# Kernel optimization log

Measured on AMD Instinct MI355X. Metric: run time of the kernel, lower is better.

## Reference

```python
"""Hybrid decoder layer: parallel head groups of multi-head latent attention (MLA,
DeepSeek-V3 style, decoupled rotary key) and forgetting attention (FoX), both
widened Mamba-block style with a SiLU gate path, one combined input projection,
one output projection, sandwich RMSNorm around the single mixer sub-layer.

Inputs:
  x          (BATCH, SEQ, D_MODEL) float32   residual stream
  positions  (BATCH, SEQ) int32              token positions (rotary in MLA heads)
  per-layer parameters stacked on a leading DEPTH axis.
Output:
  (BATCH, SEQ, D_MODEL)
"""
import jax, jax.numpy as jnp
from jax import lax
import numpy as np

D_MODEL = 2048
BATCH = 4
SEQ = 4096
DEPTH = 1

Q_BLOCK = 128
HEAD_WIDTH = 128
MLA_HEADS = (D_MODEL // 2) // HEAD_WIDTH
MLA_NOPE_DIM = 128
MLA_ROPE_DIM = 64
MLA_V_DIM = 128
MLA_QK_DIM = MLA_NOPE_DIM + MLA_ROPE_DIM
MLA_Q_RANK = 768
MLA_KV_RANK = 512
MLA_WIDTH = MLA_HEADS * MLA_V_DIM
FOX_HEADS = (D_MODEL // 2) // HEAD_WIDTH
FOX_HEAD_DIM = HEAD_WIDTH
FOX_WIDTH = FOX_HEADS * FOX_HEAD_DIM
D_MIX = MLA_WIDTH + FOX_WIDTH
ROPE_THETA = 10000.0
NORM_EPS = 1e-6
IN_SPLITS = (MLA_Q_RANK, MLA_KV_RANK, MLA_ROPE_DIM, MLA_WIDTH,
             FOX_WIDTH, FOX_WIDTH, FOX_WIDTH, FOX_HEADS, FOX_WIDTH)
D_IN = (MLA_Q_RANK + MLA_KV_RANK + MLA_ROPE_DIM + MLA_WIDTH
        + 4 * FOX_WIDTH + FOX_HEADS)


def _rms_norm(x, g):
    xf = x.astype(jnp.float32)
    y = xf * lax.rsqrt(jnp.mean(xf * xf, axis=-1, keepdims=True) + NORM_EPS)
    return (y * g.astype(jnp.float32)).astype(x.dtype)


def _rope_angles(positions, dim):
    inv_freq = ROPE_THETA ** (-jnp.arange(0, dim, 2, dtype=jnp.float32) / dim)
    ang = positions.astype(jnp.float32)[..., None] * inv_freq
    return jnp.cos(ang), jnp.sin(ang)


def _apply_rope(x, cos, sin):
    xf = x.astype(jnp.float32)
    half = xf.shape[-1] // 2
    x1, x2 = xf[..., :half], xf[..., half:]
    out = jnp.concatenate([x1 * cos - x2 * sin, x2 * cos + x1 * sin], axis=-1)
    return out.astype(x.dtype)


def _causal_block_sweep(score_fn, v):
    """Causal softmax attention over 128-query blocks.
    score_fn(start) -> float32 logits (B, H, Q_BLOCK, S); v: (B, S, H, dv).
    Returns (B, S, H*dv)."""
    b, seq = v.shape[0], v.shape[1]
    n_blocks = seq // Q_BLOCK
    key_pos = jnp.arange(seq)

    def one_block(i):
        start = i * Q_BLOCK
        logits = score_fn(start)
        q_pos = start + jnp.arange(Q_BLOCK)
        logits = jnp.where(key_pos[None, :] <= q_pos[:, None], logits, -jnp.inf)
        p = jax.nn.softmax(logits, axis=-1).astype(v.dtype)
        return jnp.einsum('bhqs,bshd->bqhd', p, v)

    out = lax.map(one_block, jnp.arange(n_blocks))
    return out.transpose(1, 0, 2, 3, 4).reshape(b, seq, -1)


def _mla_branch(q_lat, kv_lat, k_rope_raw, g_q, w_uq, g_kv, w_ukv, cos, sin):
    b, s, _ = q_lat.shape
    q = (_rms_norm(q_lat, g_q) @ w_uq).reshape(b, s, MLA_HEADS, MLA_QK_DIM)
    q_nope = q[..., :MLA_NOPE_DIM]
    q_rope = _apply_rope(q[..., MLA_NOPE_DIM:], cos[:, :, None, :], sin[:, :, None, :])
    kv = (_rms_norm(kv_lat, g_kv) @ w_ukv).reshape(b, s, MLA_HEADS, MLA_NOPE_DIM + MLA_V_DIM)
    k_nope, v = kv[..., :MLA_NOPE_DIM], kv[..., MLA_NOPE_DIM:]
    k_rope = _apply_rope(k_rope_raw, cos, sin)
    scale = MLA_QK_DIM ** -0.5

    def score(start):
        qn = lax.dynamic_slice_in_dim(q_nope, start, Q_BLOCK, axis=1)
        qr = lax.dynamic_slice_in_dim(q_rope, start, Q_BLOCK, axis=1)
        s_nope = jnp.einsum('bqhd,bshd->bhqs', qn, k_nope, preferred_element_type=jnp.float32)
        s_rope = jnp.einsum('bqhr,bsr->bhqs', qr, k_rope, preferred_element_type=jnp.float32)
        return (s_nope + s_rope) * scale

    return _causal_block_sweep(score, v)


def _fox_branch(q, k, v, f_logit, b_forget):
    b, s, _ = q.shape
    q = q.reshape(b, s, FOX_HEADS, FOX_HEAD_DIM)
    k = k.reshape(b, s, FOX_HEADS, FOX_HEAD_DIM)
    v = v.reshape(b, s, FOX_HEADS, FOX_HEAD_DIM)
    log_f = jax.nn.log_sigmoid(f_logit.astype(jnp.float32) + b_forget.astype(jnp.float32))
    c = jnp.cumsum(log_f, axis=1).transpose(0, 2, 1)
    scale = FOX_HEAD_DIM ** -0.5

    def score(start):
        qb = lax.dynamic_slice_in_dim(q, start, Q_BLOCK, axis=1)
        cq = lax.dynamic_slice_in_dim(c, start, Q_BLOCK, axis=2)
        logits = jnp.einsum('bqhd,bshd->bhqs', qb, k, preferred_element_type=jnp.float32) * scale
        return logits + cq[:, :, :, None] - c[:, :, None, :]

    return _causal_block_sweep(score, v)


def _hybrid_layer(x, cos, sin, g_pre, w_in, g_q, w_uq, g_kv, w_ukv, b_forget, w_out, g_post):
    h = _rms_norm(x, g_pre)
    proj = h @ w_in
    split_points = np.cumsum(IN_SPLITS)[:-1].tolist()
    (q_lat, kv_lat, k_rope_raw, gate_mla,
     fq, fk, fv, f_logit, gate_fox) = jnp.split(proj, split_points, axis=-1)
    o_mla = _mla_branch(q_lat, kv_lat, k_rope_raw, g_q, w_uq, g_kv, w_ukv, cos, sin) * jax.nn.silu(gate_mla)
    o_fox = _fox_branch(fq, fk, fv, f_logit, b_forget) * jax.nn.silu(gate_fox)
    o = jnp.concatenate([o_mla, o_fox], axis=-1) @ w_out
    return x + _rms_norm(o, g_post)


def setup_inputs(seed: int = 0) -> dict:
    key = jax.random.key(seed)
    ks = jax.random.split(key, 12)
    f32 = jnp.float32
    x = jax.random.normal(ks[0], (BATCH, SEQ, D_MODEL), f32)
    offsets = jax.random.randint(ks[1], (BATCH, 1), 0, 1024, dtype=jnp.int32)
    positions = jnp.arange(SEQ, dtype=jnp.int32)[None, :] + offsets
    g_pre = 1.0 + 0.02 * jax.random.normal(ks[2], (DEPTH, D_MODEL), f32)
    w_in = jax.random.normal(ks[3], (DEPTH, D_MODEL, D_IN), f32) * D_MODEL ** -0.5
    g_q_latent = 1.0 + 0.02 * jax.random.normal(ks[4], (DEPTH, MLA_Q_RANK), f32)
    w_uq = jax.random.normal(ks[5], (DEPTH, MLA_Q_RANK, MLA_HEADS * MLA_QK_DIM), f32) * MLA_Q_RANK ** -0.5
    g_kv_latent = 1.0 + 0.02 * jax.random.normal(ks[6], (DEPTH, MLA_KV_RANK), f32)
    w_ukv = jax.random.normal(ks[7], (DEPTH, MLA_KV_RANK, MLA_HEADS * (MLA_NOPE_DIM + MLA_V_DIM)), f32) * MLA_KV_RANK ** -0.5
    b_forget = 3.0 + 0.1 * jax.random.normal(ks[8], (DEPTH, FOX_HEADS), f32)
    w_out = jax.random.normal(ks[9], (DEPTH, D_MIX, D_MODEL), f32) * D_MIX ** -0.5
    g_post = 1.0 + 0.02 * jax.random.normal(ks[10], (DEPTH, D_MODEL), f32)
    return {"x": x, "positions": positions, "g_pre": g_pre, "w_in": w_in,
            "g_q_latent": g_q_latent, "w_uq": w_uq, "g_kv_latent": g_kv_latent,
            "w_ukv": w_ukv, "b_forget": b_forget, "w_out": w_out, "g_post": g_post}


def reference(x, positions, g_pre, w_in, g_q_latent, w_uq, g_kv_latent, w_ukv, b_forget, w_out, g_post):
    cos, sin = _rope_angles(positions, MLA_ROPE_DIM)
    for l in range(DEPTH):
        x = _hybrid_layer(x, cos, sin, g_pre[l], w_in[l], g_q_latent[l], w_uq[l],
                          g_kv_latent[l], w_ukv[l], b_forget[l], w_out[l], g_post[l])
    return x
```

## Files before the change

kernel.hip:

```cpp
#include <hip/hip_runtime.h>
#include <hip/hip_cooperative_groups.h>
#include <cstdio>
#include <cstdint>
namespace cg = cooperative_groups;

#ifndef MK_N_LAUNCHES
#define MK_N_LAUNCHES 1
#endif

namespace pg8 {
#define PG8_LAS __attribute__((address_space(3)))
typedef unsigned short bf16_t;
typedef short bf16x8 __attribute__((ext_vector_type(8)));
typedef float f32x4 __attribute__((ext_vector_type(4)));
typedef unsigned u32x4 __attribute__((ext_vector_type(4)));
constexpr int BM = 256, BK = 64, HALF = 128, HTB = HALF * BK * 2, STAGE_BYTES = 8 * HTB, NXCD = 8, WGM = 8;

__host__ __device__ __forceinline__ int lds_byte(int r, int c) { const int st = (r >> 4) * 2 + (c >> 5), rr = r & 15, cc = c & 31, ob = rr * 64 + cc * 2; return st * 1024 + (ob ^ (((ob >> 9) & 1) << 5)); }
__host__ __device__ __forceinline__ void stage_rc(int b, int& R, int& C) { const int st = b / 1024, sb = b % 1024, swz = sb ^ (((sb >> 9) & 1) << 5); R = (st >> 1) * 16 + swz / 64; C = (st & 1) * 32 + (swz % 64) / 2; }
__host__ __device__ __forceinline__ int perm32(int rho) { const int n = rho >> 4, i = rho & 15; return 8 * (i >> 2) + 4 * n + (i & 3); }

struct Unit { int pm, pn; };
struct Gemm { const bf16_t* A; const bf16_t* Bt; int M, N, K; };

struct StaticOrder {
    int nM, nN, nwg, G, c;
    __host__ __device__ void init(int M, int N, int G_, int c_) { nM = M / BM; nN = N / BM; nwg = nM * nN; G = G_; c = c_; }
    __host__ __device__ bool next(int i, Unit& u) const {
        const long L = (long)i * G + c; if (L >= nwg) return false;
        int wgid = (int)L; { const int q = nwg / NXCD, r = nwg % NXCD, xcd = wgid % NXCD, off = wgid / NXCD; wgid = (xcd < r ? xcd * (q + 1) : r * (q + 1) + (xcd - r) * q) + off; }
        const int nig = WGM * nN, gid = wgid / nig, fm = gid * WGM, gsz = (nM - fm) < WGM ? (nM - fm) : WGM;
        u.pm = fm + ((wgid % nig) % gsz); u.pn = (wgid % nig) / gsz; return true;
    }
    __device__ __forceinline__ void a_ready(const Unit&) const {}
    __device__ __forceinline__ void done(const Unit&) const {}
};

__device__ __forceinline__ unsigned cvt_pk_bf16(float lo, float hi) { unsigned r; asm volatile("v_cvt_pk_bf16_f32 %0, %1, %2" : "=v"(r) : "v"(lo), "v"(hi)); return r; }

template <class Epi, class Sched, bool ALIGN_EPI = false, bool SP2 = false>
__device__ __forceinline__ void gemm_phase(PG8_LAS unsigned char* lds, const Gemm g, const Sched& S, const Epi& E) {
    const int tid = threadIdx.x, wid = __builtin_amdgcn_readfirstlane(tid >> 6), lane = tid & 63, wr = wid >> 2, wc = wid & 3, fr = lane & 15, fq = lane >> 4;
    const int K = g.K, nt = K / BK;
    unsigned voffA[2], voffB[2];
#pragma unroll
    for (int i = 0; i < 2; ++i) { int R, C; stage_rc(tid * 16 + i * 8192, R, C); const int Rb = Epi::PERM ? ((R & ~31) + perm32(R & 31)) : R;
        voffA[i] = (unsigned)(R * K + C) * 2u; voffB[i] = (unsigned)(Rb * K + C) * 2u; }
    const size_t kstep = (size_t)(BK * 2);
    const size_t hstep = (size_t)HALF * K * 2;
    const size_t tstep = 2 * hstep;
    const unsigned ldsw = (unsigned)wid * 1024u;
    const int aoff = lds_byte(wr * 64 + fr, fq * 8), boff = lds_byte(wc * 32 + fr, fq * 8);
#define PG8_SA(b, h) (((b) * 2 + (h)) * HTB)
#define PG8_SB(b, h) ((4 + (b) * 2 + (h)) * HTB)
#define PG8_STAGE(bufoff, gbase, voff) do { _Pragma("unroll") for (int _i = 0; _i < 2; ++_i) \
        __builtin_amdgcn_global_load_lds((const unsigned*)((const char*)(gbase) + (voff)[_i]), (PG8_LAS unsigned*)(lds + (bufoff) + ldsw + _i * 8192), 16, 0, 0); } while (0)
#define PG8_LDA(dst, b, h) do { _Pragma("unroll") for (int m = 0; m < 4; ++m) _Pragma("unroll") for (int k = 0; k < 2; ++k) dst[m][k] = *(const PG8_LAS bf16x8*)(lds + PG8_SA(b, h) + aoff + m * 2048 + k * 1024); } while (0)
#define PG8_LDB(dst, b, h) do { _Pragma("unroll") for (int n = 0; n < 2; ++n) _Pragma("unroll") for (int k = 0; k < 2; ++k) dst[n][k] = *(const PG8_LAS bf16x8*)(lds + PG8_SB(b, h) + boff + n * 2048 + k * 1024); } while (0)
#define PG8_MMA(ai, bj, At, Bt) do { __builtin_amdgcn_s_setprio(1); _Pragma("unroll") for (int m = 0; m < 4; ++m) _Pragma("unroll") for (int n = 0; n < 2; ++n) _Pragma("unroll") for (int k = 0; k < 2; ++k) \
        acc[ai][bj][m][n] = __builtin_amdgcn_mfma_f32_16x16x32_bf16(Bt[n][k], At[m][k], acc[ai][bj][m][n], 0, 0, 0); __builtin_amdgcn_s_setprio(0); } while (0)
#define PG8_WAIT_V(n) asm volatile("s_waitcnt vmcnt(" #n ")" ::: "memory")
#define PG8_WAIT_L(n) asm volatile("s_waitcnt lgkmcnt(" #n ")" ::: "memory")
#define PG8_BAR __builtin_amdgcn_s_barrier()
#define PG8_SCHED __builtin_amdgcn_sched_barrier(0)
    Unit cur, nxt; int ui = 0;
    if (!S.next(0, cur)) return;
    f32x4 acc[2][2][4][2];
#pragma unroll
    for (int a = 0; a < 2; ++a)
#pragma unroll
        for (int b = 0; b < 2; ++b)
#pragma unroll
            for (int m = 0; m < 4; ++m)
#pragma unroll
                for (int n = 0; n < 2; ++n) acc[a][b][m][n] = (f32x4){0.f, 0.f, 0.f, 0.f};
    bf16x8 At[4][2], B0[2][2], B1[2][2];
    const char* cA = (const char*)g.A + (size_t)cur.pm * tstep; const char* cB = (const char*)g.Bt + (size_t)cur.pn * tstep;
    S.a_ready(cur);
    if constexpr (SP2) {
        PG8_STAGE(PG8_SB(0, 0), cB, voffB); PG8_STAGE(PG8_SB(0, 1), cB + hstep, voffB); PG8_STAGE(PG8_SA(0, 0), cA, voffA); PG8_STAGE(PG8_SA(0, 1), cA + hstep, voffA);
        if (wr == 1) PG8_BAR;
        PG8_WAIT_V(2); PG8_BAR;
        PG8_STAGE(PG8_SB(1, 0), cB + kstep, voffB); PG8_STAGE(PG8_SA(1, 0), cA + kstep, voffA); PG8_STAGE(PG8_SB(1, 1), cB + hstep + kstep, voffB);
        PG8_WAIT_V(6); PG8_BAR;
    } else {
        PG8_STAGE(PG8_SB(0, 0), cB, voffB); PG8_STAGE(PG8_SA(0, 0), cA, voffA); PG8_STAGE(PG8_SB(0, 1), cB + hstep, voffB); PG8_STAGE(PG8_SA(0, 1), cA + hstep, voffA);
        if (wr == 1) PG8_BAR;
        PG8_WAIT_V(4); PG8_BAR;
        PG8_STAGE(PG8_SB(1, 0), cB + kstep, voffB); PG8_STAGE(PG8_SA(1, 0), cA + kstep, voffA); PG8_STAGE(PG8_SB(1, 1), cB + hstep + kstep, voffB);
        PG8_WAIT_V(6); PG8_BAR;
    }
    for (;;) {
        const bool has_next = S.next(ui + 1, nxt);
        const char* nA = has_next ? (const char*)g.A + (size_t)nxt.pm * tstep : cA; const char* nB = has_next ? (const char*)g.Bt + (size_t)nxt.pn * tstep : cB;
        for (int t = 0; t < nt; t += 2) {
            const bool last = (t == nt - 2);
            const char* a1 = cA + (size_t)(t + 1) * kstep;
            const char* a2 = last ? nA : cA + (size_t)(t + 2) * kstep; const char* b2 = last ? nB : cB + (size_t)(t + 2) * kstep;
            const char* a3 = a2 + kstep; const char* b3 = b2 + kstep;
            if (last && has_next) S.a_ready(nxt);
            if constexpr (SP2) {
            PG8_LDB(B0, 0, 0); PG8_LDB(B1, 0, 1); PG8_SCHED; PG8_LDA(At, 0, 0); PG8_STAGE(PG8_SA(1, 1), a1 + hstep, voffA);
            PG8_WAIT_V(8); PG8_WAIT_L(0); PG8_BAR; PG8_MMA(0, 0, At, B0); PG8_MMA(0, 1, At, B1); PG8_BAR; PG8_SCHED;
            PG8_LDA(At, 0, 1); PG8_STAGE(PG8_SB(0, 0), b2, voffB); PG8_STAGE(PG8_SB(0, 1), b2 + hstep, voffB); PG8_STAGE(PG8_SA(0, 0), a2, voffA);
            PG8_WAIT_V(8); PG8_WAIT_L(0); PG8_BAR; PG8_MMA(1, 0, At, B0); PG8_MMA(1, 1, At, B1); PG8_BAR; PG8_SCHED;
            PG8_LDB(B0, 1, 0); PG8_LDB(B1, 1, 1); PG8_SCHED; PG8_LDA(At, 1, 0); PG8_STAGE(PG8_SA(0, 1), a2 + hstep, voffA);
            PG8_WAIT_V(8); PG8_WAIT_L(0); PG8_BAR; PG8_MMA(0, 0, At, B0); PG8_MMA(0, 1, At, B1); PG8_BAR; PG8_SCHED;
            PG8_LDA(At, 1, 1); PG8_STAGE(PG8_SB(1, 0), b3, voffB); PG8_STAGE(PG8_SB(1, 1), b3 + hstep, voffB); PG8_STAGE(PG8_SA(1, 0), a3, voffA);
            PG8_WAIT_V(8); PG8_WAIT_L(0); PG8_BAR; PG8_MMA(1, 0, At, B0); PG8_MMA(1, 1, At, B1); PG8_BAR; PG8_SCHED;
            } else {
            PG8_LDB(B0, 0, 0); PG8_SCHED; PG8_LDA(At, 0, 0); PG8_STAGE(PG8_SA(1, 1), a1 + hstep, voffA);
            PG8_WAIT_L(8); PG8_BAR; PG8_WAIT_L(0); PG8_MMA(0, 0, At, B0); PG8_BAR; PG8_SCHED;
            PG8_LDB(B1, 0, 1); PG8_STAGE(PG8_SB(0, 0), b2, voffB);
            PG8_BAR; PG8_WAIT_L(0); PG8_MMA(0, 1, At, B1); PG8_BAR;
            PG8_LDA(At, 0, 1); PG8_STAGE(PG8_SA(0, 0), a2, voffA);
            PG8_BAR; PG8_WAIT_L(0); PG8_MMA(1, 0, At, B0); PG8_BAR; PG8_SCHED;
            PG8_STAGE(PG8_SB(0, 1), b2 + hstep, voffB);
            PG8_WAIT_V(6); PG8_BAR; PG8_MMA(1, 1, At, B1); PG8_BAR;
            PG8_LDB(B0, 1, 0); PG8_SCHED; PG8_LDA(At, 1, 0); PG8_STAGE(PG8_SA(0, 1), a2 + hstep, voffA);
            PG8_WAIT_L(8); PG8_BAR; PG8_WAIT_L(0); PG8_MMA(0, 0, At, B0); PG8_BAR; PG8_SCHED;
            PG8_LDB(B1, 1, 1); PG8_STAGE(PG8_SB(1, 0), b3, voffB);
            PG8_BAR; PG8_WAIT_L(0); PG8_MMA(0, 1, At, B1); PG8_BAR;
            PG8_LDA(At, 1, 1); PG8_STAGE(PG8_SA(1, 0), a3, voffA);
            PG8_BAR; PG8_WAIT_L(0); PG8_MMA(1, 0, At, B0); PG8_BAR; PG8_SCHED;
            PG8_STAGE(PG8_SB(1, 1), b3 + hstep, voffB);
            PG8_WAIT_V(6); PG8_BAR; PG8_MMA(1, 1, At, B1); PG8_BAR;
            }
        }
        if constexpr (ALIGN_EPI) { if (wr == 0) PG8_BAR; }
        if constexpr (!Epi::AFTER_DRAIN) { E(acc, cur, wr, wc, fr, fq); S.done(cur); }
        if (!has_next) break;
#pragma unroll
        for (int a = 0; a < 2; ++a)
#pragma unroll
            for (int b = 0; b < 2; ++b)
#pragma unroll
                for (int m = 0; m < 4; ++m)
#pragma unroll
                    for (int n = 0; n < 2; ++n) acc[a][b][m][n] = (f32x4){0.f, 0.f, 0.f, 0.f};
        cur = nxt; cA = nA; cB = nB; ++ui;
        if constexpr (ALIGN_EPI) { if (wr == 1) PG8_BAR; }
    }
    PG8_WAIT_V(0);
    if constexpr (!ALIGN_EPI) { if (wr == 0) PG8_BAR; }
    PG8_BAR;
#undef PG8_SA
#undef PG8_SB
#undef PG8_STAGE
#undef PG8_LDA
#undef PG8_LDB
#undef PG8_MMA
#undef PG8_WAIT_V
#undef PG8_WAIT_L
#undef PG8_BAR
#undef PG8_SCHED
}
}

// ... 158 lines not shown
constexpr int v_rd_off(int d0, int ks, int half) { return d0 * 512 + ks * 4096 + half * 2048; }
__device__ __forceinline__ int crow(int r, int hi) { return (r & 3) + 8 * (r >> 2) + 4 * hi; }
__device__ __forceinline__ unsigned cvtpk(float lo, float hi) { unsigned r; asm volatile("v_cvt_pk_bf16_f32 %0, %1, %2" : "=v"(r) : "v"(lo), "v"(hi)); return r; }

__device__ __forceinline__ void mask_tile(f32x16& p0, f32x16& p1, int dq) {
    const float NEG = -__builtin_inff();
#pragma unroll
    for (int r = 0; r < 16; ++r) { const int c = (r & 3) + 8 * (r >> 2);
        if (dq - c < 0) p0[r] = NEG;
        if (dq - c - 32 < 0) p1[r] = NEG; }
}
__device__ __forceinline__ void softmax_tile(f32x16& p0, f32x16& p1, float& m_reg, float& l_reg, float& alpha, bf16x8& pa0, bf16x8& pa1, bf16x8& pa2, bf16x8& pa3) {
    float pmax = p0[0];
#pragma unroll
    for (int r = 1; r < 16; ++r) pmax = fmaxf(pmax, p0[r]);
#pragma unroll
    for (int r = 0; r < 16; ++r) pmax = fmaxf(pmax, p1[r]);
    { auto rr = __builtin_amdgcn_permlane32_swap(__float_as_uint(pmax), __float_as_uint(pmax), false, false);
      pmax = fmaxf(__uint_as_float(rr[0]), __uint_as_float(rr[1])); }
    float mn;
    if (__builtin_expect(__all(pmax - m_reg <= THR), 1)) { mn = m_reg; alpha = 1.f; }
    else { mn = fmaxf(m_reg, pmax); alpha = __builtin_amdgcn_exp2f(m_reg - mn); m_reg = mn; }
#pragma unroll
    for (int r = 0; r < 16; ++r) { p0[r] = __builtin_amdgcn_exp2f(p0[r] - mn); p1[r] = __builtin_amdgcn_exp2f(p1[r] - mn); }
    float ps = 0.f;
#pragma unroll
    for (int r = 0; r < 16; ++r) ps += p0[r];
#pragma unroll
    for (int r = 0; r < 16; ++r) ps += p1[r];
    { auto rr = __builtin_amdgcn_permlane32_swap(__float_as_uint(ps), __float_as_uint(ps), false, false);
      ps = __uint_as_float(rr[0]) + __uint_as_float(rr[1]); }
    l_reg = l_reg * alpha + ps;
#define PK4(P, B_, OUT) do { unsigned a0 = cvtpk(P[B_+0], P[B_+1]), a1 = cvtpk(P[B_+2], P[B_+3]);                          \
        unsigned b0 = cvtpk(P[B_+4], P[B_+5]), b1 = cvtpk(P[B_+6], P[B_+7]);                                             \
        auto r0 = __builtin_amdgcn_permlane32_swap(a0, b0, false, false); auto r1 = __builtin_amdgcn_permlane32_swap(a1, b1, false, false); \
        u32x4 w = {r0[0], r1[0], r0[1], r1[1]}; OUT = *reinterpret_cast<bf16x8*>(&w); } while (0)
    PK4(p0, 0, pa0); PK4(p0, 8, pa1); PK4(p1, 0, pa2); PK4(p1, 8, pa3);
#undef PK4
}
template <int DQK>
__device__ __forceinline__ void qkt(f32x16& p0, f32x16& p1, const char* Kb, int r32, int hi, const bf16x8* qr, const char* qpk) {
    p0 = f32x16{}; p1 = f32x16{};
    const char* kb[4];
#pragma unroll
    for (int dd = 0; dd < 4; ++dd) kb[dd] = Kb + KSWZ(r32, (dd * 16 + hi * 8) * 2);
#pragma unroll
    for (int d0 = 0; d0 < 8; ++d0) { const char* a = kb[d0 & 3] + (d0 >> 2) * 128;
        bf16x8 b0 = *reinterpret_cast<const bf16x8*>(a);
        bf16x8 b1 = *reinterpret_cast<const bf16x8*>(a + 32 * 256);
        bf16x8 qf; if (DQK == 128 && d0 >= 4) qf = *reinterpret_cast<const bf16x8*>(qpk + (d0 - 4) * 1024); else qf = qr[d0];
        p0 = __builtin_amdgcn_mfma_f32_32x32x16_bf16(b0, qf, p0, 0, 0, 0);
        p1 = __builtin_amdgcn_mfma_f32_32x32x16_bf16(b1, qf, p1, 0, 0, 0); }
    if constexpr (DQK == 192) {
#pragma unroll
        for (int d0 = 0; d0 < 4; ++d0) { const char* a = Kb + 16384 + r32 * 128 + (((d0 * 16 + hi * 8) * 2) ^ ((r32 & 7) << 4));
            bf16x8 b0 = *reinterpret_cast<const bf16x8*>(a);
            bf16x8 b1 = *reinterpret_cast<const bf16x8*>(a + 32 * 128);
            const bf16x8 qf = *reinterpret_cast<const bf16x8*>(qpk + d0 * 1024);
            p0 = __builtin_amdgcn_mfma_f32_32x32x16_bf16(b0, qf, p0, 0, 0, 0);
            p1 = __builtin_amdgcn_mfma_f32_32x32x16_bf16(b1, qf, p1, 0, 0, 0); }
    }
}
template <int VOFF>
__device__ __forceinline__ void pv_tile(f32x16* o, int vb0, bf16x8 pa0, bf16x8 pa1, bf16x8 pa2, bf16x8 pa3) {
#define TRRD(dst, off) asm volatile("ds_read_b64_tr_b16 %0, %1 offset:%2" : "=&v"(dst) : "v"(vb0), "i"(off) : "memory")
#define PV_D0(d0) do { s16x4 l0, l1, l2, l3, h0, h1, h2, h3; constexpr int b_ = VOFF + v_rd_off(d0, 0, 0); \
        TRRD(l0, b_); TRRD(h0, b_ + 2048); TRRD(l1, b_ + 4096); TRRD(h1, b_ + 6144); TRRD(l2, b_ + 8192); TRRD(h2, b_ + 10240); TRRD(l3, b_ + 12288); TRRD(h3, b_ + 14336); \
        asm volatile("s_waitcnt lgkmcnt(0)" ::: "memory"); SBAR(); \
        o[d0] = __builtin_amdgcn_mfma_f32_32x32x16_bf16(pa0, (bf16x8){l0[0], l0[1], l0[2], l0[3], h0[0], h0[1], h0[2], h0[3]}, o[d0], 0, 0, 0);   \
        o[d0] = __builtin_amdgcn_mfma_f32_32x32x16_bf16(pa1, (bf16x8){l1[0], l1[1], l1[2], l1[3], h1[0], h1[1], h1[2], h1[3]}, o[d0], 0, 0, 0);   \
        o[d0] = __builtin_amdgcn_mfma_f32_32x32x16_bf16(pa2, (bf16x8){l2[0], l2[1], l2[2], l2[3], h2[0], h2[1], h2[2], h2[3]}, o[d0], 0, 0, 0);   \
        o[d0] = __builtin_amdgcn_mfma_f32_32x32x16_bf16(pa3, (bf16x8){l3[0], l3[1], l3[2], l3[3], h3[0], h3[1], h3[2], h3[3]}, o[d0], 0, 0, 0); } while (0)
    PV_D0(0); PV_D0(1); PV_D0(2); PV_D0(3);
#undef PV_D0
#undef TRRD
}

template <int DQK, bool FOX>
__device__ __forceinline__ void attn_unit(char* lds, const bf16* Q, int ldq, const bf16* K, int ldk, const bf16* V, int ldv, const float* cfs, const bf16* Gp, bf16* Op, int qb) {
    const int tid = threadIdx.x, wid = __builtin_amdgcn_readfirstlane(tid >> 6), lane = tid & 63, r32 = lane & 31, hi = lane >> 5;
    const int q0 = qb * QB, NT = 4 * (qb + 1);
    char* K_lds = lds + OFF_K; char* V_lds = lds + OFF_V; float* ck_l = (float*)(lds + OFF_CK);
    float* wsf = (float*)(lds + OFF_WS) + wid * 64; float* li_l = wsf; float* al_l = wsf + 32;
    constexpr int NQR = DQK / 16 - 4;
    bf16x8 qr[NQR];
    char* qpk = lds + OFF_QP + wid * 4096 + (hi * 32 + r32) * 16;
    { const bf16* qp = Q + (size_t)(q0 + wid * QBLK + r32) * ldq + hi * 8;
#pragma unroll
      for (int d0 = 0; d0 < NQR; ++d0) qr[d0] = *(const bf16x8*)(qp + d0 * 16);
#pragma unroll
      for (int d0 = 0; d0 < 4; ++d0) *(bf16x8*)(qpk + d0 * 1024) = *(const bf16x8*)(qp + (NQR + d0) * 16); }
    float cq = 0.f; if constexpr (FOX) cq = cfs[q0 + wid * QBLK + r32];
    unsigned koff[2], voff[2], kroff = 0;
#pragma unroll
    for (int j = 0; j < 2; ++j) { const int p = wid + 8 * j;
        { const int row = 4 * p + (lane >> 4), c = (lane & 15) ^ (row & 7); koff[j] = (unsigned)(row * ldk + c * 8) * 2u; }
        { const int st = 2 * p + (lane >> 5), kk = 8 * (st >> 2) + ((lane & 31) >> 2), k = (kk & ~0xC) | ((kk & 4) << 1) | ((kk & 8) >> 1); voff[j] = (unsigned)(k * ldv + 32 * (st & 3) + 8 * (lane & 3)) * 2u; } }
    if constexpr (DQK == 192) { const int row = 8 * wid + (lane >> 3), c = (lane & 7) ^ (row & 7); kroff = (unsigned)(row * ldk + 128 + c * 8) * 2u; }
    const int vb0 = (int)(uintptr_t)V_lds + v_rd_base(lane);
    LAS unsigned char* ldsl = (LAS unsigned char*)(uintptr_t)(unsigned)(uintptr_t)lds;
#define A_DMA(t, bf) do { const char* kt_ = (const char*)K + (size_t)(t) * KVBLK * ldk * 2; const char* vt_ = (const char*)V + (size_t)(t) * KVBLK * ldv * 2; \
        _Pragma("unroll") for (int j_ = 0; j_ < 2; ++j_) { \
            __builtin_amdgcn_global_load_lds((const unsigned*)(kt_ + koff[j_]), (LAS unsigned*)(ldsl + OFF_K + (bf) * SHM_K + (wid + 8 * j_) * 1024), 16, 0, 0); \
            __builtin_amdgcn_global_load_lds((const unsigned*)(vt_ + voff[j_]), (LAS unsigned*)(ldsl + OFF_V + (bf) * SHM_V + (wid + 8 * j_) * 1024), 16, 0, 0); } \
        if constexpr (DQK == 192) __builtin_amdgcn_global_load_lds((const unsigned*)(kt_ + kroff), (LAS unsigned*)(ldsl + OFF_K + (bf) * SHM_K + 16384 + wid * 1024), 16, 0, 0); \
        if constexpr (FOX) { if (wid == 0) __builtin_amdgcn_global_load_lds((const unsigned*)(cfs + (t) * KVBLK + lane), (LAS unsigned*)(ldsl + OFF_CK + (bf) * 256), 4, 0, 0); } } while (0)
#define A_SYNC() do { asm volatile("s_waitcnt vmcnt(0)" ::: "memory"); __syncthreads(); } while (0)
    A_DMA(0, 0);
    A_SYNC();
    float m_reg = -1e30f, l_reg = 0.f; f32x16 o[4] = {};
#define A_STEP(KB, t) do { \
        if ((t) + 1 < NT) A_DMA((t) + 1, (KB) ^ 1); \
        const int jb_ = (t) - (NT - 4); \
        if (jb_ < 0 || 64 * jb_ <= 32 * wid + 31) { \
            f32x16 p0, p1; float alpha; bf16x8 pa0, pa1, pa2, pa3; \
            qkt<DQK>(p0, p1, K_lds + (KB) * SHM_K, r32, hi, qr, qpk); \
            if constexpr (FOX) { const float* ckp = ck_l + (KB) * 64 + 4 * hi; \
                _Pragma("unroll") for (int g_ = 0; g_ < 4; ++g_) { const f32x4 c0 = *(const f32x4*)(ckp + 8 * g_), c1 = *(const f32x4*)(ckp + 32 + 8 * g_); \
                    _Pragma("unroll") for (int e_ = 0; e_ < 4; ++e_) { p0[4 * g_ + e_] += cq - c0[e_]; p1[4 * g_ + e_] += cq - c1[e_]; } } } \
            if (jb_ >= 0 && 64 * jb_ + 63 > 32 * wid) mask_tile(p0, p1, 32 * wid + r32 - 64 * jb_ - 4 * hi); \
            softmax_tile(p0, p1, m_reg, l_reg, alpha, pa0, pa1, pa2, pa3); \
            if (__any(alpha < 1.f)) { if (hi == 0) al_l[r32] = alpha; asm volatile("s_waitcnt lgkmcnt(0)" ::: "memory"); \
                _Pragma("unroll") for (int d_ = 0; d_ < 4; ++d_) _Pragma("unroll") for (int r = 0; r < 16; ++r) o[d_][r] *= al_l[crow(r, hi)]; } \
            SBAR(); pv_tile<(KB) * SHM_V>(o, vb0, pa0, pa1, pa2, pa3); \
        } \
        A_SYNC(); } while (0)
    for (int t = 0; t < NT; t += 2) { A_STEP(0, t); A_STEP(1, t + 1); }
#undef A_STEP
#undef A_DMA
#undef A_SYNC
    if (hi == 0) li_l[r32] = l_reg; asm volatile("s_waitcnt lgkmcnt(0)" ::: "memory");
    bf16* stg = (bf16*)(lds + wid * 8192);
#pragma unroll
    for (int r = 0; r < 16; ++r) { const int orow = crow(r, hi); const float rl = __builtin_amdgcn_rcpf(li_l[orow]);
#pragma unroll
        for (int d0 = 0; d0 < 4; ++d0) stg[orow * 128 + d0 * 32 + r32] = (bf16)f2bf(o[d0][r] * rl); }
    asm volatile("s_waitcnt lgkmcnt(0)" ::: "memory");
#pragma unroll
    for (int i = 0; i < 8; ++i) { const int row = i * 4 + (lane >> 4), ch = lane & 15;
        const u32x4 v = *(const u32x4*)(stg + row * 128 + ch * 8);
        const size_t go = (size_t)(q0 + wid * QBLK + row) * 2048 + ch * 8;
        const u32x4 g = *(const u32x4*)(Gp + go); u32x4 w;
        w.x = cvtpk(bflo(v.x) * bflo(g.x), bfhi(v.x) * bfhi(g.x)); w.y = cvtpk(bflo(v.y) * bflo(g.y), bfhi(v.y) * bfhi(g.y));
        w.z = cvtpk(bflo(v.z) * bflo(g.z), bfhi(v.z) * bfhi(g.z)); w.w = cvtpk(bflo(v.w) * bflo(g.w), bfhi(v.w) * bfhi(g.w));
        *(u32x4*)(Op + go) = w; }
    __syncthreads();
}
#undef KSWZ
#undef SBAR
}

__device__ __forceinline__ void transpose_item(const float* W, int ldw, int K, const float* g, bf16* WT, int dst_row0, int src_col0, int nvalid, int k0, LAS float* scr, int lane) {
    const int n = lane & 31; const bool ok = (src_col0 >= 0) && (n < nvalid);
#pragma unroll 8
    for (int i = 0; i < 32; ++i) { const int kk = 2 * i + (lane >> 5); float v = 0.f; if (ok) { v = W[(size_t)(k0 + kk) * ldw + src_col0 + n]; if (g) v *= g[k0 + kk]; } scr[kk * 33 + n] = v; }
    asm volatile("s_waitcnt lgkmcnt(0)" ::: "memory");
    const int c = lane & 7;
#pragma unroll
    for (int j = 0; j < 4; ++j) { const int nn = (lane >> 3) + 8 * j; const LAS float* s = scr + (8 * c) * 33 + nn;
        u32x4 o; o.x = pk2(s[0 * 33], s[1 * 33]); o.y = pk2(s[2 * 33], s[3 * 33]); o.z = pk2(s[4 * 33], s[5 * 33]); o.w = pk2(s[6 * 33], s[7 * 33]);
        *(u32x4*)(WT + (size_t)(dst_row0 + nn) * K + k0 + 8 * c) = o; }
    asm volatile("s_waitcnt lgkmcnt(0)" ::: "memory");
}
__device__ __forceinline__ void win_src(int r0, int& src, int& nv) {
    nv = 32;
    if (r0 < 1280) src = r0;
    else if (r0 < 2304) src = 1344 + (r0 - 1280);
    else if (r0 < 3328) src = 2368 + (r0 - 2304);
    else if (r0 < 4352) src = 3392 + (r0 - 3328);
    else if (r0 < 5376) src = 4416 + (r0 - 4352);
    else if (r0 < 6400) src = 5448 + (r0 - 5376);
    else if (r0 == 6400) src = 1280;
    else if (r0 == 6432) { src = 5440; nv = 8; }
    else if (r0 == 6528) src = 1312;
    else src = -1;
}
__device__ __forceinline__ int wuq_src(int r0) {
    if (r0 < 1024) return (r0 >> 7) * 192 + (r0 & 127);
    const int q = r0 - 1024, t = q >> 8, bj = (q >> 7) & 1, wc = (q >> 5) & 3;
    return (4 * t + wc) * 192 + 128 + 32 * bj;
}


#define XB_TMO      128
#define XB_XCNT(j)  (256  + 64 * (j))
#define XB_XSUB(j)  (1280 + 64 * (j))
#define XB_XGEN(j)  (2304 + 64 * (j))
#define XB_TOP      3328
#define XB_TOPGEN   3392
#define XCD_BAR_WORDS 3456
#define XB_SPIN_CAP (1u << 18)
__device__ __forceinline__ unsigned xb_ld(unsigned* p)              { return __hip_atomic_load(p, __ATOMIC_RELAXED, __HIP_MEMORY_SCOPE_AGENT); }
__device__ __forceinline__ unsigned xb_add(unsigned* p, unsigned v) { return __hip_atomic_fetch_add(p, v, __ATOMIC_RELAXED, __HIP_MEMORY_SCOPE_AGENT); }
__device__ __forceinline__ unsigned xb_xcc_id() { return (unsigned)__builtin_amdgcn_s_getreg((3 << 11) | 20) & 0xFu; }
#define XB_SPIN(cond, bar) do { unsigned _sp = 0; while (cond) { __builtin_amdgcn_s_sleep(1); \
    if ((++_sp & 255u) == 0u) { if (xb_ld(&(bar)[XB_TMO])) break; if (_sp > XB_SPIN_CAP) { atomicAdd(&(bar)[XB_TMO], 1u); break; } } } } while (0)
struct XcdBarrier { unsigned* bar; unsigned x; volatile LAS unsigned* st; };
__device__ __forceinline__ XcdBarrier xcd_barrier_post(unsigned* bar, volatile LAS unsigned* st) {
    XcdBarrier b; b.bar = bar; b.x = xb_xcc_id(); b.st = st;
    if (threadIdx.x == 0) (void)xb_add(&bar[XB_XCNT(b.x)], 1u);
    return b;
}
__device__ __forceinline__ void xcd_barrier_complete(unsigned* bar, unsigned x, unsigned& nloc, unsigned& nx) {
    const unsigned G = gridDim.x * gridDim.y * gridDim.z;
    unsigned sum, cnt, mine, sp = 0u;
    for (;;) {
        sum = 0u; cnt = 0u; mine = 0u;
#pragma unroll
        for (unsigned j = 0; j < 16; ++j) { const unsigned c = xb_ld(&bar[XB_XCNT(j)]); sum += c; cnt += (c > 0u) ? 1u : 0u; mine = (j == x) ? c : mine; }
        if (sum == G) break;
        __builtin_amdgcn_s_sleep(1);
        if ((++sp & 255u) == 0u) { if (xb_ld(&bar[XB_TMO])) break; if (sp > XB_SPIN_CAP) { atomicAdd(&bar[XB_TMO], 1u); break; } }
    }
    nloc = mine > 0u ? mine : 1u; nx = cnt > 0u ? cnt : 1u;
}
__device__ __forceinline__ void xcd_barrier(const XcdBarrier& b) {
    asm volatile("s_waitcnt vmcnt(0)" ::: "memory");
    __syncthreads();
    if (threadIdx.x == 0) {
        unsigned* bar = b.bar;
        __builtin_amdgcn_s_waitcnt(0);
        unsigned nloc = b.st[0], nx = b.st[1];
        if (nloc == 0u) { xcd_barrier_complete(bar, b.x, nloc, nx); b.st[0] = nloc; b.st[1] = nx; }
        const unsigned old = xb_add(&bar[XB_XSUB(b.x)], 1u);
        const unsigned gen = old / nloc;
        if (old + 1u == (gen + 1u) * nloc) {
            __builtin_amdgcn_fence(__ATOMIC_RELEASE, "agent");
            asm volatile("s_waitcnt vmcnt(0)" ::: "memory");
            const unsigned og = xb_add(&bar[XB_TOP], 1u);
            const unsigned tg = og / nx;
            if (og + 1u == (tg + 1u) * nx) xb_add(&bar[XB_TOPGEN], 1u);
            else XB_SPIN(xb_ld(&bar[XB_TOPGEN]) == tg, bar);
            __builtin_amdgcn_fence(__ATOMIC_ACQUIRE, "agent");
            xb_add(&bar[XB_XGEN(b.x)], 1u);
            asm volatile("s_waitcnt vmcnt(0)" ::: "memory");
        } else {
            XB_SPIN(xb_ld(&bar[XB_XGEN(b.x)]) == gen, bar);
            __builtin_amdgcn_fence(__ATOMIC_ACQUIRE, "agent");
            asm volatile("s_waitcnt vmcnt(0)" ::: "memory");
        }
    }
    __syncthreads();
}

struct Args { const float* x; const int* pos; const float* g_pre; const float* w_in; const float* g_q; const float* w_uq; const float* g_kv; const float* w_ukv;
              const float* b_forget; const float* w_out; const float* g_post; float* out; unsigned char* ws; int ph_lo, ph_hi; };

__global__ void __launch_bounds__(512, 2) hybrid_fwd(Args a) {
    extern __shared__ __attribute__((aligned(16))) unsigned char lds[];
    cg::grid_group grid = cg::this_grid();
    const int tid = threadIdx.x, lane = tid & 63, wave = __builtin_amdgcn_readfirstlane(tid >> 6);
    const int G = gridDim.x, bx = blockIdx.x; const int vcu = (G % 8 == 0) ? (bx % 8) * (G / 8) + bx / 8 : bx;
    unsigned char* ws = a.ws;
    float* rstd_x = (float*)(ws + WS_RSTDX); float* partq = (float*)(ws + WS_PARTQ); float* partkv = (float*)(ws + WS_PARTKV); float* party = (float*)(ws + WS_PARTY);
    float* flog = (float*)(ws + WS_FLOG); float* cf = (float*)(ws + WS_CF); float* cosT = (float*)(ws + WS_COS); float* sinT = (float*)(ws + WS_SIN);
    bf16* Win_t = (bf16*)(ws + WS_WIN); bf16* Wuq_t = (bf16*)(ws + WS_WUQ); bf16* Wukv_t = (bf16*)(ws + WS_WUKV); bf16* Wout_t = (bf16*)(ws + WS_WOUT);
    bf16* Xb = (bf16*)(ws + WS_XB); bf16* Ob = (bf16*)(ws + WS_O); bf16* qlat = (bf16*)(ws + WS_QLAT); bf16* kvlat = (bf16*)(ws + WS_KVLAT); bf16* Gb = (bf16*)(ws + WS_G);
    bf16* Qf = (bf16*)(ws + WS_QF); bf16* Kf = (bf16*)(ws + WS_KF); bf16* Vf = (bf16*)(ws + WS_VF); bf16* Yb = (bf16*)(ws + WS_Y);
    bf16* Qm = (bf16*)(ws + WS_QM); bf16* Km = (bf16*)(ws + WS_KM); bf16* Vm = (bf16*)(ws + WS_VM);
    const int lo = a.ph_lo, hi = a.ph_hi;
#ifndef PH_MASK
#define PH_MASK 63
#endif
#define IN(k) (((PH_MASK >> (k)) & 1) && lo <= (k) && (k) < hi)
#define BOTH(k) (IN(k) && IN((k) + 1))
    LAS unsigned char* ldsl = (LAS unsigned char*)lds;
    volatile LAS unsigned* bst = (volatile LAS unsigned*)(ldsl + LDS_BYTES - 64);
    if (tid < 2) bst[tid] = 0u;
    __syncthreads();
    XcdBarrier xbar = xcd_barrier_post((unsigned*)(ws + WS_CTL), bst);

    if (IN(0)) {
        LAS float* scr = (LAS float*)(ldsl + wave * 16384);
        const int gw = vcu * 8 + wave, NGW = G * 8;
        constexpr int I_IN = 32 * 208, I_UQ = 12 * 48, I_UKV = 8 * 64, I_OUT = 32 * 64, NITEMS = I_IN + I_UQ + I_UKV + I_OUT;
        for (int it = gw; it < NITEMS; it += NGW) {
            int r = it;
            if (r < I_IN) { const int kb = r / 208, nb = r % 208; int src, nv; win_src(nb * 32, src, nv); transpose_item(a.w_in, DIN, 2048, a.g_pre, Win_t, nb * 32, src, nv, kb * 64, scr, lane); continue; } r -= I_IN;
            if (r < I_UQ) { const int kb = r / 48, nb = r % 48; transpose_item(a.w_uq, 1536, 768, a.g_q, Wuq_t, nb * 32, wuq_src(nb * 32), 32, kb * 64, scr, lane); continue; } r -= I_UQ;
            if (r < I_UKV) { const int kb = r / 64, nb = r % 64; transpose_item(a.w_ukv, 2048, 512, a.g_kv, Wukv_t, nb * 32, nb * 32, 32, kb * 64, scr, lane); continue; } r -= I_UKV;
            { const int kb = r / 64, nb = r % 64; transpose_item(a.w_out, 2048, 2048, nullptr, Wout_t, nb * 32, nb * 32, 32, kb * 64, scr, lane); }
        }
        for (int m = gw; m < M; m += NGW) {
            const f32x4* xr = (const f32x4*)(a.x + (size_t)m * DM) + lane; f32x4 v[8]; float s = 0.f;
#pragma unroll
            for (int j = 0; j < 8; ++j) { v[j] = xr[64 * j]; s += (v[j][0] * v[j][0] + v[j][1] * v[j][1]) + (v[j][2] * v[j][2] + v[j][3] * v[j][3]); }
            s = wave_sum(s); if (lane == 0) rstd_x[m] = 1.f / sqrtf(s * (1.f / DM) + EPS);
            u32x2* o8 = (u32x2*)(Xb + (size_t)m * DM) + lane;
#pragma unroll
            for (int j = 0; j < 8; ++j) { u32x2 w; w.x = pk2(v[j][0], v[j][1]); w.y = pk2(v[j][2], v[j][3]); o8[64 * j] = w; }
        }
        for (int e = (vcu * 512 + tid); e < M * 32; e += G * 512) { const int row = e >> 5, i = e & 31;
            const float inv = exp2f(-(float)i * (13.287712379549449f / 32.f)); const float ang = (float)a.pos[row] * inv;
            const float n = rintf(ang * 0.15915494309189535f); float r = fmaf(-n, 6.28318548202514648f, ang); r = fmaf(-n, -1.7484555e-7f, r);
            cosT[e] = __cosf(r); sinT[e] = __sinf(r); }
    }
    if (BOTH(0)) grid.sync();

    if (IN(1)) {
        pg8::Gemm g{Xb, Win_t, M, NIN_PAD, 2048}; pg8::StaticOrder S; S.init(M, NIN_PAD, G, bx);
        EpiIn E{rstd_x, qlat, kvlat, Gb, Qf, Kf, Vf, Km, flog, partq, partkv, cosT, sinT};
        pg8::gemm_phase<EpiIn, pg8::StaticOrder, true, true>(ldsl, g, S, E);
    }
    if (BOTH(1)) xcd_barrier(xbar);

    if (IN(2)) {
        const int gw = bx * 8 + wave;
        if (gw < BATCH * NH) { const int b = gw >> 3, h = gw & 7; const float bf = a.b_forget[h];
            const float* fl = flog + ((size_t)b * SEQ + 64 * lane) * 8 + h; float run = 0.f;
            for (int j = 0; j < 64; ++j) { const float z = fl[j * 8] + bf; run += fminf(z, 0.f) - log1pf(expf(-fabsf(z))); }
            float incl = run;
#pragma unroll
            for (int o = 1; o < 64; o <<= 1) { const float t = __shfl_up(incl, o); if (lane >= o) incl += t; }
            float acc = incl - run; float* cp = cf + (size_t)gw * SEQ + 64 * lane;
            for (int j = 0; j < 64; ++j) { const float z = fl[j * 8] + bf; acc += fminf(z, 0.f) - log1pf(expf(-fabsf(z))); cp[j] = acc * LOG2E; }
        }
        { pg8::Gemm g{qlat, Wuq_t, M, 1536, QRANK}; pg8::StaticOrder S; S.init(M, 1536, G, bx);
          EpiQ E{partq, Qm, cosT, sinT};
          pg8::gemm_phase<EpiQ, pg8::StaticOrder, true, true>(ldsl, g, S, E); }
        { pg8::Gemm g{kvlat, Wukv_t, M, 2048, KVRANK}; pg8::StaticOrder S; S.init(M, 2048, G, bx);
          EpiKV E{partkv, Km, Vm};
          pg8::gemm_phase<EpiKV, pg8::StaticOrder, true, true>(ldsl, g, S, E); }
    }
    if (BOTH(2)) xcd_barrier(xbar);

    if (IN(3)) {
        for (int v = vcu; v < 256; v += G) {
            const int s = v & 3, w = v >> 2, b = w >> 4, hh = w & 15, hd = hh & 7, swp = hh >> 3;
            const size_t rb = (size_t)b * SEQ;
#pragma unroll 1
            for (int i = 0; i < 2; ++i) {
                const int qb = __builtin_amdgcn_readfirstlane(swp ? (i == 0 ? 8 + s : 7 - s) : (i == 0 ? 15 - s : s));
                att::attn_unit<192, false>((char*)lds, Qm + rb * 1536 + hd * 192, 1536, Km + rb * 1536 + hd * 192, 1536, Vm + rb * 1024 + hd * 128, 1024, nullptr,
                                           Gb + rb * 2048 + hd * 128, Ob + rb * 2048 + hd * 128, qb);
            }
#pragma unroll 1
            for (int i = 0; i < 2; ++i) {
                const int qb = __builtin_amdgcn_readfirstlane(swp ? (i == 0 ? 15 - s : s) : (i == 0 ? 8 + s : 7 - s));
                att::attn_unit<128, true>((char*)lds, Qf + rb * 1024 + hd * 128, 1024, Kf + rb * 1024 + hd * 128, 1024, Vf + rb * 1024 + hd * 128, 1024, cf + (size_t)(b * 8 + hd) * SEQ,
                                          Gb + rb * 2048 + 1024 + hd * 128, Ob + rb * 2048 + 1024 + hd * 128, qb);
            }
        }
    }
    if (BOTH(3)) xcd_barrier(xbar);

    if (IN(4)) {
        pg8::Gemm g{Ob, Wout_t, M, 2048, 2048}; pg8::StaticOrder S; S.init(M, 2048, G, bx);
        EpiOut E{Yb, party};
        pg8::gemm_phase<EpiOut, pg8::StaticOrder, true, true>(ldsl, g, S, E);
    }
    if (BOTH(4)) xcd_barrier(xbar);

    if (IN(5)) {
        const int gw = vcu * 8 + wave, NGW = G * 8;
        for (int m = gw; m < M; m += NGW) {
            float s = (lane < 32) ? party[(size_t)m * 32 + lane] : 0.f; s = wave_sum(s);
            const float rs = 1.f / sqrtf(s * (1.f / DM) + EPS);
            const f32x4* xr = (const f32x4*)(a.x + (size_t)m * DM) + lane; const f32x4* gp = (const f32x4*)a.g_post + lane;
            const u32x2* yr = (const u32x2*)(Yb + (size_t)m * DM) + lane; f32x4* orow = (f32x4*)(a.out + (size_t)m * DM) + lane;
#pragma unroll
            for (int j = 0; j < 8; ++j) { const f32x4 xv = xr[64 * j], gv = gp[64 * j]; const u32x2 y = yr[64 * j];
                f32x4 o; o[0] = xv[0] + bflo(y.x) * rs * gv[0]; o[1] = xv[1] + bfhi(y.x) * rs * gv[1]; o[2] = xv[2] + bflo(y.y) * rs * gv[2]; o[3] = xv[3] + bfhi(y.y) * rs * gv[3];
                orow[64 * j] = o; }
        }
    }
#undef IN
#undef BOTH
}

extern "C" void kernel_launch(void* const* d_in, const int* in_sizes, int n_in, void* d_out, int out_size, void* d_ws, size_t ws_size, hipStream_t stream) {
    static int grid = 0;
    if (grid == 0) {
        if (n_in != 11 || in_sizes[0] != M * DM || out_size != M * DM || ws_size < WS_END) { fprintf(stderr, "kernel_launch: shape mismatch n_in %d in0 %d out %d ws %zu\n", n_in, n_in > 0 ? in_sizes[0] : -1, out_size, ws_size); grid = -1; return; }
        int dev = 0, cus = 0, per_cu = 0;
        if (hipGetDevice(&dev) != hipSuccess || hipDeviceGetAttribute(&cus, hipDeviceAttributeMultiprocessorCount, dev) != hipSuccess) { grid = -1; return; }
        if (hipFuncSetAttribute((const void*)hybrid_fwd, hipFuncAttributeMaxDynamicSharedMemorySize, LDS_BYTES) != hipSuccess) { fprintf(stderr, "kernel_launch: hipFuncSetAttribute failed\n"); grid = -1; return; }
        if (hipOccupancyMaxActiveBlocksPerMultiprocessor(&per_cu, (const void*)hybrid_fwd, 512, LDS_BYTES) != hipSuccess || per_cu < 1) { fprintf(stderr, "kernel_launch: occupancy query says %d\n", per_cu); per_cu = 1; }
        (void)hipGetLastError();
        grid = cus;
    }
    if (grid < 0) return;
    if (hipMemsetAsync((char*)d_ws + WS_CTL, 0, CTL_BYTES, stream) != hipSuccess) { fprintf(stderr, "kernel_launch: memset failed\n"); return; }
    Args a{};
    a.x = (const float*)d_in[0]; a.pos = (const int*)d_in[1]; a.g_pre = (const float*)d_in[2]; a.w_in = (const float*)d_in[3]; a.g_q = (const float*)d_in[4]; a.w_uq = (const float*)d_in[5];
    a.g_kv = (const float*)d_in[6]; a.w_ukv = (const float*)d_in[7]; a.b_forget = (const float*)d_in[8]; a.w_out = (const float*)d_in[9]; a.g_post = (const float*)d_in[10];
    a.out = (float*)d_out; a.ws = (unsigned char*)d_ws;
#if MK_N_LAUNCHES == 1
    a.ph_lo = 0; a.ph_hi = 6;
    void* args[] = {&a};
    hipError_t e = hipLaunchCooperativeKernel((const void*)hybrid_fwd, dim3(grid), dim3(512), args, LDS_BYTES, stream);
    if (e != hipSuccess) fprintf(stderr, "cooperative launch failed: %s (grid %d)\n", hipGetErrorString(e), grid);
#else
    for (int p = 0; p < 6; ++p) { a.ph_lo = p; a.ph_hi = p + 1; hipLaunchKernelGGL(hybrid_fwd, dim3(grid), dim3(512), LDS_BYTES, stream, a); }
#endif
}
```

Baseline: 1.268 ms.

## Batch loads in transpose, norm and residual phases; parallelize forget-gate cumsum per block

Adds probe macros that can repeat each phase, all defaulting to a single pass. Beyond that, it batches the weight-transpose loads into registers before applying the gain. The pre-norm and final residual loops now process two rows per wave with nontemporal loads and stores. The forget-gate cumulative sum is rewritten to use a whole 512-thread block per (batch, head) with an LDS cross-wave scan instead of one wave. The aim is more memory-level parallelism in the bandwidth-bound phases, at the cost of higher register pressure and an extra block barrier in phase 2.

```diff
diff --git a/kernel.hip b/kernel.hip
--- a/kernel.hip
+++ b/kernel.hip
@@ -4,6 +4,27 @@
 #include <cstdint>
 namespace cg = cooperative_groups;
 
+#ifndef PROBE_REP0
+#define PROBE_REP0 1
+#endif
+#ifndef PROBE_REP1
+#define PROBE_REP1 1
+#endif
+#ifndef PROBE_REP2
+#define PROBE_REP2 1
+#endif
+#ifndef PROBE_REP3
+#define PROBE_REP3 1
+#endif
+#ifndef PROBE_REP4
+#define PROBE_REP4 1
+#endif
+#ifndef PROBE_REP5
+#define PROBE_REP5 1
+#endif
+#ifndef PROBE_DUP
+#define PROBE_DUP -1
+#endif
 #ifndef MK_N_LAUNCHES
 #define MK_N_LAUNCHES 1
 #endif
@@ -468,8 +489,14 @@
 
 __device__ __forceinline__ void transpose_item(const float* W, int ldw, int K, const float* g, bf16* WT, int dst_row0, int src_col0, int nvalid, int k0, LAS float* scr, int lane) {
     const int n = lane & 31; const bool ok = (src_col0 >= 0) && (n < nvalid);
-#pragma unroll 8
-    for (int i = 0; i < 32; ++i) { const int kk = 2 * i + (lane >> 5); float v = 0.f; if (ok) { v = W[(size_t)(k0 + kk) * ldw + src_col0 + n]; if (g) v *= g[k0 + kk]; } scr[kk * 33 + n] = v; }
+    float tv[32];
+#pragma unroll
+    for (int i = 0; i < 32; ++i) { const int kk = 2 * i + (lane >> 5); tv[i] = ok ? W[(size_t)(k0 + kk) * ldw + src_col0 + n] : 0.f; }
+    if (g) {
+#pragma unroll
+        for (int i = 0; i < 32; ++i) tv[i] *= g[k0 + 2 * i + (lane >> 5)]; }
+#pragma unroll
+    for (int i = 0; i < 32; ++i) scr[(2 * i + (lane >> 5)) * 33 + n] = tv[i];
     asm volatile("s_waitcnt lgkmcnt(0)" ::: "memory");
     const int c = lane & 7;
 #pragma unroll
@@ -586,7 +613,7 @@
     __syncthreads();
     XcdBarrier xbar = xcd_barrier_post((unsigned*)(ws + WS_CTL), bst);
 
-    if (IN(0)) {
+    if (IN(0)) for (int rep_ = 0; rep_ < PROBE_REP0; ++rep_) {
         LAS float* scr = (LAS float*)(ldsl + wave * 16384);
         const int gw = vcu * 8 + wave, NGW = G * 8;
         constexpr int I_IN = 32 * 208, I_UQ = 12 * 48, I_UKV = 8 * 64, I_OUT = 32 * 64, NITEMS = I_IN + I_UQ + I_UKV + I_OUT;
@@ -597,14 +624,18 @@
             if (r < I_UKV) { const int kb = r / 64, nb = r % 64; transpose_item(a.w_ukv, 2048, 512, a.g_kv, Wukv_t, nb * 32, nb * 32, 32, kb * 64, scr, lane); continue; } r -= I_UKV;
             { const int kb = r / 64, nb = r % 64; transpose_item(a.w_out, 2048, 2048, nullptr, Wout_t, nb * 32, nb * 32, 32, kb * 64, scr, lane); }
         }
-        for (int m = gw; m < M; m += NGW) {
-            const f32x4* xr = (const f32x4*)(a.x + (size_t)m * DM) + lane; f32x4 v[8]; float s = 0.f;
-#pragma unroll
-            for (int j = 0; j < 8; ++j) { v[j] = xr[64 * j]; s += (v[j][0] * v[j][0] + v[j][1] * v[j][1]) + (v[j][2] * v[j][2] + v[j][3] * v[j][3]); }
-            s = wave_sum(s); if (lane == 0) rstd_x[m] = 1.f / sqrtf(s * (1.f / DM) + EPS);
-            u32x2* o8 = (u32x2*)(Xb + (size_t)m * DM) + lane;
-#pragma unroll
-            for (int j = 0; j < 8; ++j) { u32x2 w; w.x = pk2(v[j][0], v[j][1]); w.y = pk2(v[j][2], v[j][3]); o8[64 * j] = w; }
+        for (int m = gw; m < M; m += 2 * NGW) {
+            const int m2 = m + NGW;
+            const f32x4* xr = (const f32x4*)(a.x + (size_t)m * DM) + lane; const f32x4* xr2 = (const f32x4*)(a.x + (size_t)m2 * DM) + lane; f32x4 v[8], v2[8]; float s = 0.f, s2 = 0.f;
+#pragma unroll
+            for (int j = 0; j < 8; ++j) { v[j] = __builtin_nontemporal_load(xr + 64 * j); v2[j] = __builtin_nontemporal_load(xr2 + 64 * j); }
+#pragma unroll
+            for (int j = 0; j < 8; ++j) { s += (v[j][0] * v[j][0] + v[j][1] * v[j][1]) + (v[j][2] * v[j][2] + v[j][3] * v[j][3]); s2 += (v2[j][0] * v2[j][0] + v2[j][1] * v2[j][1]) + (v2[j][2] * v2[j][2] + v2[j][3] * v2[j][3]); }
+            s = wave_sum(s); s2 = wave_sum(s2);
+            if (lane == 0) { rstd_x[m] = 1.f / sqrtf(s * (1.f / DM) + EPS); rstd_x[m2] = 1.f / sqrtf(s2 * (1.f / DM) + EPS); }
+            u32x2* o8 = (u32x2*)(Xb + (size_t)m * DM) + lane; u32x2* o82 = (u32x2*)(Xb + (size_t)m2 * DM) + lane;
+#pragma unroll
+            for (int j = 0; j < 8; ++j) { u32x2 w; w.x = pk2(v[j][0], v[j][1]); w.y = pk2(v[j][2], v[j][3]); o8[64 * j] = w; u32x2 w2; w2.x = pk2(v2[j][0], v2[j][1]); w2.y = pk2(v2[j][2], v2[j][3]); o82[64 * j] = w2; }
         }
         for (int e = (vcu * 512 + tid); e < M * 32; e += G * 512) { const int row = e >> 5, i = e & 31;
             const float inv = exp2f(-(float)i * (13.287712379549449f / 32.f)); const float ang = (float)a.pos[row] * inv;
@@ -613,23 +644,37 @@
     }
     if (BOTH(0)) grid.sync();
 
-    if (IN(1)) {
+    if (IN(1)) for (int rep_ = 0; rep_ < PROBE_REP1; ++rep_) {
         pg8::Gemm g{Xb, Win_t, M, NIN_PAD, 2048}; pg8::StaticOrder S; S.init(M, NIN_PAD, G, bx);
         EpiIn E{rstd_x, qlat, kvlat, Gb, Qf, Kf, Vf, Km, flog, partq, partkv, cosT, sinT};
         pg8::gemm_phase<EpiIn, pg8::StaticOrder, true, true>(ldsl, g, S, E);
     }
     if (BOTH(1)) xcd_barrier(xbar);
 
-    if (IN(2)) {
-        const int gw = bx * 8 + wave;
-        if (gw < BATCH * NH) { const int b = gw >> 3, h = gw & 7; const float bf = a.b_forget[h];
-            const float* fl = flog + ((size_t)b * SEQ + 64 * lane) * 8 + h; float run = 0.f;
-            for (int j = 0; j < 64; ++j) { const float z = fl[j * 8] + bf; run += fminf(z, 0.f) - log1pf(expf(-fabsf(z))); }
-            float incl = run;
+    if (IN(2)) for (int rep_ = 0; rep_ < PROBE_REP2; ++rep_) {
+        if (bx < BATCH * NH) {
+            const int b = bx >> 3, h = bx & 7; const float bf = a.b_forget[h];
+            const float* fl = flog + ((size_t)b * SEQ + 8 * tid) * 8 + h; float lf[8];
+#pragma unroll
+            for (int j = 0; j < 8; ++j) lf[j] = fl[j * 8] + bf;
+#pragma unroll
+            for (int j = 0; j < 8; ++j) { const float z = lf[j]; lf[j] = fminf(z, 0.f) - log1pf(expf(-fabsf(z))); }
+#pragma unroll
+            for (int j = 1; j < 8; ++j) lf[j] += lf[j - 1];
+            float incl = lf[7];
 #pragma unroll
             for (int o = 1; o < 64; o <<= 1) { const float t = __shfl_up(incl, o); if (lane >= o) incl += t; }
-            float acc = incl - run; float* cp = cf + (size_t)gw * SEQ + 64 * lane;
-            for (int j = 0; j < 64; ++j) { const float z = fl[j * 8] + bf; acc += fminf(z, 0.f) - log1pf(expf(-fabsf(z))); cp[j] = acc * LOG2E; }
+            volatile LAS float* wtot = (volatile LAS float*)(ldsl + LDS_BYTES - 128);
+            if (lane == 63) wtot[wave] = incl;
+            __syncthreads();
+            float off = incl - lf[7];
+            for (int w2 = 0; w2 < wave; ++w2) off += wtot[w2];
+            float* cp = cf + (size_t)bx * SEQ + 8 * tid;
+            f32x4 o0, o1;
+#pragma unroll
+            for (int j = 0; j < 4; ++j) { o0[j] = (off + lf[j]) * LOG2E; o1[j] = (off + lf[4 + j]) * LOG2E; }
+            *(f32x4*)cp = o0; *(f32x4*)(cp + 4) = o1;
+            __syncthreads();
         }
         { pg8::Gemm g{qlat, Wuq_t, M, 1536, QRANK}; pg8::StaticOrder S; S.init(M, 1536, G, bx);
           EpiQ E{partq, Qm, cosT, sinT};
@@ -640,7 +685,7 @@
     }
     if (BOTH(2)) xcd_barrier(xbar);
 
-    if (IN(3)) {
+    if (IN(3)) for (int rep_ = 0; rep_ < PROBE_REP3; ++rep_) {
         for (int v = vcu; v < 256; v += G) {
             const int s = v & 3, w = v >> 2, b = w >> 4, hh = w & 15, hd = hh & 7, swp = hh >> 3;
             const size_t rb = (size_t)b * SEQ;
@@ -660,24 +705,35 @@
     }
     if (BOTH(3)) xcd_barrier(xbar);
 
-    if (IN(4)) {
+    if (IN(4)) for (int rep_ = 0; rep_ < PROBE_REP4; ++rep_) {
         pg8::Gemm g{Ob, Wout_t, M, 2048, 2048}; pg8::StaticOrder S; S.init(M, 2048, G, bx);
         EpiOut E{Yb, party};
         pg8::gemm_phase<EpiOut, pg8::StaticOrder, true, true>(ldsl, g, S, E);
     }
     if (BOTH(4)) xcd_barrier(xbar);
 
-    if (IN(5)) {
+    if (IN(5)) for (int rep_ = 0; rep_ < PROBE_REP5; ++rep_) {
         const int gw = vcu * 8 + wave, NGW = G * 8;
-        for (int m = gw; m < M; m += NGW) {
-            float s = (lane < 32) ? party[(size_t)m * 32 + lane] : 0.f; s = wave_sum(s);
-            const float rs = 1.f / sqrtf(s * (1.f / DM) + EPS);
-            const f32x4* xr = (const f32x4*)(a.x + (size_t)m * DM) + lane; const f32x4* gp = (const f32x4*)a.g_post + lane;
-            const u32x2* yr = (const u32x2*)(Yb + (size_t)m * DM) + lane; f32x4* orow = (f32x4*)(a.out + (size_t)m * DM) + lane;
-#pragma unroll
-            for (int j = 0; j < 8; ++j) { const f32x4 xv = xr[64 * j], gv = gp[64 * j]; const u32x2 y = yr[64 * j];
-                f32x4 o; o[0] = xv[0] + bflo(y.x) * rs * gv[0]; o[1] = xv[1] + bfhi(y.x) * rs * gv[1]; o[2] = xv[2] + bflo(y.y) * rs * gv[2]; o[3] = xv[3] + bfhi(y.y) * rs * gv[3];
-                orow[64 * j] = o; }
+        const f32x4* gp = (const f32x4*)a.g_post + lane; f32x4 gv[8];
+#pragma unroll
+        for (int j = 0; j < 8; ++j) gv[j] = gp[64 * j];
+        for (int m = gw; m < M; m += 2 * NGW) {
+            const int m2 = m + NGW;
+            float s = (lane < 32) ? party[(size_t)m * 32 + lane] : 0.f, s2 = (lane < 32) ? party[(size_t)m2 * 32 + lane] : 0.f;
+            const f32x4* xr = (const f32x4*)(a.x + (size_t)m * DM) + lane; const f32x4* xr2 = (const f32x4*)(a.x + (size_t)m2 * DM) + lane;
+            const u32x2* yr = (const u32x2*)(Yb + (size_t)m * DM) + lane; const u32x2* yr2 = (const u32x2*)(Yb + (size_t)m2 * DM) + lane;
+            f32x4 xv[8], xv2[8]; u32x2 y[8], y2[8];
+#pragma unroll
+            for (int j = 0; j < 8; ++j) { xv[j] = __builtin_nontemporal_load(xr + 64 * j); xv2[j] = __builtin_nontemporal_load(xr2 + 64 * j); y[j] = __builtin_nontemporal_load(yr + 64 * j); y2[j] = __builtin_nontemporal_load(yr2 + 64 * j); }
+            s = wave_sum(s); s2 = wave_sum(s2);
+            const float rs = 1.f / sqrtf(s * (1.f / DM) + EPS), rs2 = 1.f / sqrtf(s2 * (1.f / DM) + EPS);
+            f32x4* orow = (f32x4*)(a.out + (size_t)m * DM) + lane; f32x4* orow2 = (f32x4*)(a.out + (size_t)m2 * DM) + lane;
+#pragma unroll
+            for (int j = 0; j < 8; ++j) {
+                f32x4 o; o[0] = xv[j][0] + bflo(y[j].x) * rs * gv[j][0]; o[1] = xv[j][1] + bfhi(y[j].x) * rs * gv[j][1]; o[2] = xv[j][2] + bflo(y[j].y) * rs * gv[j][2]; o[3] = xv[j][3] + bfhi(y[j].y) * rs * gv[j][3];
+                __builtin_nontemporal_store(o, orow + 64 * j);
+                f32x4 o2; o2[0] = xv2[j][0] + bflo(y2[j].x) * rs2 * gv[j][0]; o2[1] = xv2[j][1] + bfhi(y2[j].x) * rs2 * gv[j][1]; o2[2] = xv2[j][2] + bflo(y2[j].y) * rs2 * gv[j][2]; o2[3] = xv2[j][3] + bfhi(y2[j].y) * rs2 * gv[j][3];
+                __builtin_nontemporal_store(o2, orow2 + 64 * j); }
         }
     }
 #undef IN
@@ -707,6 +763,6 @@
     hipError_t e = hipLaunchCooperativeKernel((const void*)hybrid_fwd, dim3(grid), dim3(512), args, LDS_BYTES, stream);
     if (e != hipSuccess) fprintf(stderr, "cooperative launch failed: %s (grid %d)\n", hipGetErrorString(e), grid);
 #else
-    for (int p = 0; p < 6; ++p) { a.ph_lo = p; a.ph_hi = p + 1; hipLaunchKernelGGL(hybrid_fwd, dim3(grid), dim3(512), LDS_BYTES, stream, a); }
-#endif
-}
+    for (int p = 0; p < 6; ++p) { a.ph_lo = p; a.ph_hi = p + 1; for (int r = 0; r < (p == PROBE_DUP ? 2 : 1); ++r) hipLaunchKernelGGL(hybrid_fwd, dim3(grid), dim3(512), LDS_BYTES, stream, a); }
+#endif
+}
```

Result: faster. 1.147 ms (-9.5%).
